# Optimization experiments

Hardware: AMD Instinct MI355X
Metric: run time of the kernel (lower is better)

The kernel has to match this reference:

```python
import jax, jax.numpy as jnp
from jax import lax
import numpy as np

D_MODEL = 1024
BATCH = 8
SEQ = 4096
DEPTH = 2

HEAD_DIM = 64
N_HEADS_FOX = 4
N_HEADS_NSA = 4
N_HEADS_SWA = 4
N_KV_SWA = 2
N_HEADS_DIL = 4
N_HEADS_MIX = N_HEADS_FOX + N_HEADS_NSA + N_HEADS_SWA + N_HEADS_DIL
D_MIX = N_HEADS_MIX * HEAD_DIM
D_FF = 2816
BLOCK = 128
NSA_CMP_LEN = 32
NSA_CMP_STRIDE = 16
NSA_CMP_HIDDEN = 128
NSA_SEL_LEN = 64
NSA_TOPN = 16
NSA_WINDOW = 512
SWA_WINDOW = 128
DIL_PAIRS = ((128, 1), (512, 4), (2048, 16))
RMS_EPS = 1e-6

IN_SPLITS = (
    ('fox_q', N_HEADS_FOX * HEAD_DIM), ('fox_k', N_HEADS_FOX * HEAD_DIM),
    ('fox_v', N_HEADS_FOX * HEAD_DIM), ('fox_f', N_HEADS_FOX),
    ('nsa_q', N_HEADS_NSA * HEAD_DIM),
    ('nsa_k_cmp', HEAD_DIM), ('nsa_v_cmp', HEAD_DIM),
    ('nsa_k_slc', HEAD_DIM), ('nsa_v_slc', HEAD_DIM),
    ('nsa_k_win', HEAD_DIM), ('nsa_v_win', HEAD_DIM),
    ('nsa_gate', 3 * N_HEADS_NSA),
    ('swa_q', N_HEADS_SWA * HEAD_DIM), ('swa_k', N_KV_SWA * HEAD_DIM), ('swa_v', N_KV_SWA * HEAD_DIM),
    ('dil_q', N_HEADS_DIL * HEAD_DIM), ('dil_k', N_HEADS_DIL * HEAD_DIM), ('dil_v', N_HEADS_DIL * HEAD_DIM),
)
D_IN = sum(w for _, w in IN_SPLITS)


def rms_norm(x, g):
    xf = x.astype(jnp.float32)
    y = xf * lax.rsqrt(jnp.mean(xf * xf, axis=-1, keepdims=True) + RMS_EPS)
    return (y * g.astype(jnp.float32)).astype(x.dtype)


def swiglu(x, w_gate, w_up, w_down):
    return (jax.nn.silu(x @ w_gate) * (x @ w_up)) @ w_down


def split_columns(z):
    parts = {}
    off = 0
    for name, w in IN_SPLITS:
        parts[name] = z[..., off:off + w]
        off += w
    return parts


def to_heads(t, n):
    b, s, _ = t.shape
    return t.reshape(b, s, n, HEAD_DIM).transpose(0, 2, 1, 3)


def alibi_slopes():
    n = N_HEADS_SWA + N_HEADS_NSA + N_HEADS_DIL
    return jnp.asarray(2.0 ** (-8.0 * np.arange(1, n + 1) / n), jnp.float32)


def masked_softmax(s, mask):
    s = jnp.where(mask, s, -jnp.inf)
    m = jnp.max(s, axis=-1, keepdims=True)
    m = jnp.where(jnp.isfinite(m), m, 0.0)
    e = jnp.where(mask, jnp.exp(s - m), 0.0)
    return e / jnp.maximum(jnp.sum(e, axis=-1, keepdims=True), 1e-30)


def banded_attention(q, k, v, max_dist, slopes):
    b, h, l, hd = q.shape
    n_prev = -(-max_dist // BLOCK)
    nb = -(-l // BLOCK)
    pad = nb * BLOCK - l
    qb = jnp.pad(q, ((0, 0), (0, 0), (0, pad), (0, 0))).reshape(b, h, nb, BLOCK, hd)

    def windows(t):
        tp = jnp.pad(t, ((0, 0), (0, 0), (n_prev * BLOCK, pad), (0, 0))).reshape(b, h, nb + n_prev, BLOCK, hd)
        return jnp.concatenate([tp[:, :, j:j + nb] for j in range(n_prev + 1)], axis=3)

    kw, vw = windows(k), windows(v)
    width = (n_prev + 1) * BLOCK
    qpos = jnp.arange(nb)[:, None, None] * BLOCK + jnp.arange(BLOCK)[None, :, None]
    kpos = jnp.arange(nb)[:, None, None] * BLOCK + jnp.arange(width)[None, None, :] - n_prev * BLOCK
    dist = qpos - kpos
    mask = (dist >= 0) & (dist <= max_dist) & (kpos >= 0)
    s = jnp.einsum('bhnqd,bhnkd->bhnqk', qb, kw).astype(jnp.float32) * (hd ** -0.5)
    s = s - slopes.astype(jnp.float32)[:, None, None, None] * dist.astype(jnp.float32)
    s = jnp.where(mask, s, -jnp.inf)
    m = jnp.max(s, axis=-1, keepdims=True)
    e = jnp.exp(s - m)
    den = jnp.sum(e, axis=-1, keepdims=True)
    out = jnp.einsum('bhnqk,bhnkd->bhnqd', (e / den).astype(v.dtype), vw)
    lse = (m + jnp.log(den))[..., 0]
    out = out.reshape(b, h, nb * BLOCK, hd)[:, :, :l]
    lse = lse.reshape(b, h, nb * BLOCK)[:, :, :l]
    return out, lse


def forgetting_attention(q, k, v, log_f):
    b, h, s_len, hd = q.shape
    c = jnp.cumsum(log_f.astype(jnp.float32), axis=-1)
    nb = s_len // BLOCK
    qb = q.reshape(b, h, nb, BLOCK, hd).transpose(2, 0, 1, 3, 4)
    cb = c.reshape(b, h, nb, BLOCK).transpose(2, 0, 1, 3)
    kpos = jnp.arange(s_len)

    def one_block(args):
        i, q_i, c_i = args
        s = jnp.einsum('bhqd,bhkd->bhqk', q_i, k).astype(jnp.float32) * (hd ** -0.5)
        s = s + c_i[..., :, None] - c[..., None, :]
        qpos = i * BLOCK + jnp.arange(BLOCK)
        s = jnp.where(kpos[None, :] <= qpos[:, None], s, -jnp.inf)
        p = jax.nn.softmax(s, axis=-1)
        return jnp.einsum('bhqk,bhkd->bhqd', p.astype(v.dtype), v)

    out = lax.map(one_block, (jnp.arange(nb), qb, cb))
    return out.transpose(1, 2, 0, 3, 4).reshape(b, h, s_len, hd)


def nsa_attention(q, k_cmp, v_cmp, k_slc, v_slc, k_win, v_win, gate_logits, cmp_pe, cmp_w1, cmp_w2, slopes):
    b, h, s_len, hd = q.shape
    scale = hd ** -0.5
    t_pos = jnp.arange(s_len)
    sl = slopes.astype(jnp.float32)

    n_chunk = s_len // NSA_CMP_STRIDE
    n_cmp = n_chunk - 1

    def compress(t, idx):
        ch = t.reshape(b, n_chunk, NSA_CMP_STRIDE, hd)
        blocks = jnp.concatenate([ch[:, :-1], ch[:, 1:]], axis=2) + cmp_pe[idx]
        hid = jax.nn.silu(jnp.einsum('bnld,lde->bne', blocks, cmp_w1[idx]))
        return hid @ cmp_w2[idx]

    kc, vc = compress(k_cmp, 0), compress(v_cmp, 1)
    cmp_start = jnp.arange(n_cmp) * NSA_CMP_STRIDE
    cmp_dist = t_pos[:, None] - (cmp_start + NSA_CMP_LEN - 1)[None, :]
    s_cmp = jnp.einsum('bhtd,bnd->bhtn', q, kc).astype(jnp.float32) * scale
    s_cmp = s_cmp - sl[:, None, None] * cmp_dist.astype(jnp.float32)
    p_cmp = masked_softmax(s_cmp, cmp_dist >= 0)
    o_cmp = jnp.einsum('bhtn,bnd->bhtd', p_cmp.astype(vc.dtype), vc)

    n_sel = s_len // NSA_SEL_LEN
    sel_start = jnp.arange(n_sel) * NSA_SEL_LEN
    overlap = ((cmp_start[:, None] <= sel_start[None, :] + NSA_SEL_LEN - 1)
               & (cmp_start[:, None] + NSA_CMP_LEN - 1 >= sel_start[None, :])).astype(jnp.float32)
    imp = jnp.einsum('bhtn,nj->btj', p_cmp, overlap)
    cur = t_pos // NSA_SEL_LEN
    jj = jnp.arange(n_sel)
    causal_sel = sel_start[None, :] <= t_pos[:, None]
    forced = (jj[None, :] == 0) | (jj[None, :] == cur[:, None]) | (jj[None, :] == cur[:, None] - 1)
    score = jnp.where(causal_sel, jnp.where(forced, jnp.inf, imp), -jnp.inf)
    n_top = min(NSA_TOPN, n_sel)
    top_val, top_idx = lax.top_k(score, n_top)
    sel_ok = top_val > -jnp.inf

    ks_blocks = k_slc.reshape(b, n_sel, NSA_SEL_LEN, hd)
    vs_blocks = v_slc.reshape(b, n_sel, NSA_SEL_LEN, hd)
    nb = s_len // BLOCK
    qb = q.reshape(b, h, nb, BLOCK, hd).transpose(2, 0, 1, 3, 4)
    ib = top_idx.reshape(b, nb, BLOCK, n_top).transpose(1, 0, 2, 3)
    okb = sel_ok.reshape(b, nb, BLOCK, n_top).transpose(1, 0, 2, 3)
    gather = jax.vmap(lambda blocks, ix: blocks[ix])
    n_keys = n_top * NSA_SEL_LEN

    def one_block(args):
        i, q_i, idx_i, ok_i = args
        kg = gather(ks_blocks, idx_i).reshape(b, BLOCK, n_keys, hd)
        vg = gather(vs_blocks, idx_i).reshape(b, BLOCK, n_keys, hd)
        kpos = (idx_i[..., None] * NSA_SEL_LEN + jnp.arange(NSA_SEL_LEN)).reshape(b, BLOCK, n_keys)
        qpos = i * BLOCK + jnp.arange(BLOCK)
        dist = qpos[None, :, None] - kpos
        mask = (dist >= 0) & jnp.repeat(ok_i, NSA_SEL_LEN, axis=-1)
        s = jnp.einsum('bhqd,bqkd->bhqk', q_i, kg).astype(jnp.float32) * scale
        s = s - sl[None, :, None, None] * dist[:, None].astype(jnp.float32)
        p = masked_softmax(s, mask[:, None])
        return jnp.einsum('bhqk,bqkd->bhqd', p.astype(vg.dtype), vg)

    o_slc = lax.map(one_block, (jnp.arange(nb), qb, ib, okb))
    o_slc = o_slc.transpose(1, 2, 0, 3, 4).reshape(b, h, s_len, hd)

    kw = jnp.broadcast_to(k_win[:, None], (b, h, s_len, hd))
    vw = jnp.broadcast_to(v_win[:, None], (b, h, s_len, hd))
    o_win, _ = banded_attention(q, kw, vw, NSA_WINDOW - 1, slopes)

    g = jax.nn.sigmoid(gate_logits).reshape(b, s_len, h, 3).transpose(0, 2, 1, 3).astype(q.dtype)
    return g[..., 0:1] * o_cmp + g[..., 1:2] * o_slc + g[..., 2:3] * o_win


def sink_window_attention(q, k, v, sinks, slopes):
    rep = q.shape[1] // k.shape[1]
    k = jnp.repeat(k, rep, axis=1)
    v = jnp.repeat(v, rep, axis=1)
    out, lse = banded_attention(q, k, v, SWA_WINDOW - 1, slopes)
    keep = jax.nn.sigmoid(lse - sinks.astype(jnp.float32)[None, :, None])
    return out * keep[..., None].astype(out.dtype)


def dilated_attention(q, k, v, slopes):
    b, h, s_len, hd = q.shape
    outs, lses = [], []
    for window, d in DIL_PAIRS:
        def strided(t):
            return t.reshape(b, h, s_len // d, d, hd).transpose(0, 1, 3, 2, 4).reshape(b, h * d, s_len // d, hd)
        o, l = banded_attention(strided(q), strided(k), strided(v), window // d, jnp.repeat(slopes, d) * d)
        outs.append(o.reshape(b, h, d, s_len // d, hd).transpose(0, 1, 3, 2, 4).reshape(b, h, s_len, hd))
        lses.append(l.reshape(b, h, d, s_len // d).transpose(0, 1, 3, 2).reshape(b, h, s_len))
    w = jax.nn.softmax(jnp.stack(lses, axis=0), axis=0)
    return jnp.einsum('gbhs,gbhsd->bhsd', w.astype(q.dtype), jnp.stack(outs, axis=0))


def hybrid_mixer(hn, w_in, fox_b_f, nsa_cmp_pe, nsa_cmp_w1, nsa_cmp_w2, swa_sinks, w_out):
    b, s_len, _ = hn.shape
    z = split_columns(hn @ w_in)
    slopes = alibi_slopes()
    sl_swa = slopes[:N_HEADS_SWA]
    sl_nsa = slopes[N_HEADS_SWA:N_HEADS_SWA + N_HEADS_NSA]
    sl_dil = slopes[N_HEADS_SWA + N_HEADS_NSA:]

    log_f = jax.nn.log_sigmoid((z['fox_f'] + fox_b_f).astype(jnp.float32)).transpose(0, 2, 1)
    o_a = forgetting_attention(to_heads(z['fox_q'], N_HEADS_FOX), to_heads(z['fox_k'], N_HEADS_FOX),
                               to_heads(z['fox_v'], N_HEADS_FOX), log_f)
    o_b = nsa_attention(to_heads(z['nsa_q'], N_HEADS_NSA), z['nsa_k_cmp'], z['nsa_v_cmp'],
                        z['nsa_k_slc'], z['nsa_v_slc'], z['nsa_k_win'], z['nsa_v_win'], z['nsa_gate'],
                        nsa_cmp_pe, nsa_cmp_w1, nsa_cmp_w2, sl_nsa)
    o_c = sink_window_attention(to_heads(z['swa_q'], N_HEADS_SWA), to_heads(z['swa_k'], N_KV_SWA),
                                to_heads(z['swa_v'], N_KV_SWA), swa_sinks, sl_swa)
    o_d = dilated_attention(to_heads(z['dil_q'], N_HEADS_DIL), to_heads(z['dil_k'], N_HEADS_DIL),
                            to_heads(z['dil_v'], N_HEADS_DIL), sl_dil)
    o = jnp.concatenate([o_a, o_b.astype(o_a.dtype), o_c.astype(o_a.dtype), o_d.astype(o_a.dtype)], axis=1)
    o = o.transpose(0, 2, 1, 3).reshape(b, s_len, D_MIX).astype(hn.dtype)
    return o @ w_out


def setup_inputs(seed: int = 0) -> dict:
    key = jax.random.key(seed)
# ... rest of the reference not shown
```

## Files before the change

### kernel.hip

```cpp
#include <hip/hip_runtime.h>
#include <cstdio>
#include <cstdint>
#include <cmath>
namespace pg8 {
#define PG8_LAS __attribute__((address_space(3)))
typedef unsigned short bf16_t;
typedef short bf16x8 __attribute__((ext_vector_type(8)));
typedef float f32x4 __attribute__((ext_vector_type(4)));
typedef unsigned u32x4 __attribute__((ext_vector_type(4)));
constexpr int BM = 256, BK = 64, HALF = 128, HTB = HALF * BK * 2  , STAGE_BYTES = 8 * HTB, NXCD = 8, WGM = 8;

__host__ __device__ __forceinline__ int lds_byte(int r, int c) { const int st = (r >> 4) * 2 + (c >> 5), rr = r & 15, cc = c & 31, ob = rr * 64 + cc * 2; return st * 1024 + (ob ^ (((ob >> 9) & 1) << 5)); }
__host__ __device__ __forceinline__ void stage_rc(int b, int& R, int& C) { const int st = b / 1024, sb = b % 1024, swz = sb ^ (((sb >> 9) & 1) << 5); R = (st >> 1) * 16 + swz / 64; C = (st & 1) * 32 + (swz % 64) / 2; }
__host__ __device__ __forceinline__ int perm32(int rho) { const int n = rho >> 4, i = rho & 15; return 8 * (i >> 2) + 4 * n + (i & 3); }

struct Unit { int pm, pn; };
struct Gemm { const bf16_t* A; const bf16_t* Bt; int M, N, K; };

struct StaticOrder {
    int nM, nN, nwg, G, c;
    __host__ __device__ void init(int M, int N, int G_, int c_) { nM = M / BM; nN = N / BM; nwg = nM * nN; G = G_; c = c_; }
    __host__ __device__ bool next(int i, Unit& u) const {
        const long L = (long)i * G + c; if (L >= nwg) return false;
        int wgid = (int)L; { const int q = nwg / NXCD, r = nwg % NXCD, xcd = wgid % NXCD, off = wgid / NXCD; wgid = (xcd < r ? xcd * (q + 1) : r * (q + 1) + (xcd - r) * q) + off; }
// ... 48 lines not shown
    static constexpr bool PERM = true, AFTER_DRAIN = false;
    const float* base; float* xout; bf16_t* XG; const float* gnext; float* ssq; float alpha;
    __device__ __forceinline__ void operator()(const f32x4 (&acc)[2][2][4][2], const Unit& u, int wr, int wc, int fr, int fq) const {
        const int row0 = u.pm * BM + wr * 64 + fr; const int col0 = u.pn * BM + wc * 32 + 8 * fq;
        f32x4 gv[2][2];
#pragma unroll
        for (int bj = 0; bj < 2; ++bj)
#pragma unroll
            for (int n = 0; n < 2; ++n) gv[bj][n] = *(const f32x4*)(gnext + col0 + bj * HALF + 4 * n);
#pragma unroll
        for (int ai = 0; ai < 2; ++ai)
#pragma unroll
            for (int m = 0; m < 4; ++m) {
                const int row = row0 + ai * HALF + m * 16; float ss = 0.f;
#pragma unroll
                for (int bj = 0; bj < 2; ++bj) {
                    const size_t off = (size_t)row * 1024 + col0 + bj * HALF;
                    const f32x4 b0 = *(const f32x4*)(base + off), b1 = *(const f32x4*)(base + off + 4);
                    const f32x4 v0 = b0 + acc[ai][bj][m][0] * alpha, v1 = b1 + acc[ai][bj][m][1] * alpha;
                    *(f32x4*)(xout + off) = v0; *(f32x4*)(xout + off + 4) = v1;
                    ss += (v0[0] * v0[0] + v0[1] * v0[1]) + (v0[2] * v0[2] + v0[3] * v0[3]) + (v1[0] * v1[0] + v1[1] * v1[1]) + (v1[2] * v1[2] + v1[3] * v1[3]);
                    const f32x4 y0 = v0 * gv[bj][0], y1 = v1 * gv[bj][1];
                    u32x4 w; w.x = cvt_pk_bf16(y0[0], y0[1]); w.y = cvt_pk_bf16(y0[2], y0[3]); w.z = cvt_pk_bf16(y1[0], y1[1]); w.w = cvt_pk_bf16(y1[2], y1[3]);
                    *(u32x4*)(XG + off) = w;
                }
                ss += __shfl_xor(ss, 16); ss += __shfl_xor(ss, 32);
                if (fq == 0) ssq[(size_t)row * 16 + u.pn * 4 + wc] = ss;
                if (m & 1) asm volatile("" ::: "memory");
            }
    }
};
struct EpiZ {
    static constexpr bool PERM = true, AFTER_DRAIN = false;
    bf16_t* Z; float* ZS; const float* ssq; int ldz;
    __device__ __forceinline__ void operator()(const f32x4 (&acc)[2][2][4][2], const Unit& u, int wr, int wc, int fr, int fq) const {
        const int row0 = u.pm * BM + wr * 64 + fr; const int col0 = u.pn * BM + wc * 32 + 8 * fq;
        const bool small = (u.pn == 10) && (wc == 0) && (fq < 2);
        float rsv[2][4]; row_rstd8(rsv, ssq, row0, fq);
#pragma unroll
        for (int ai = 0; ai < 2; ++ai)
#pragma unroll
            for (int m = 0; m < 4; ++m) {
                const int row = row0 + ai * HALF + m * 16; const float rs = rsv[ai][m];
#pragma unroll
                for (int bj = 0; bj < 2; ++bj) {
                    const f32x4 v0 = acc[ai][bj][m][0] * rs, v1 = acc[ai][bj][m][1] * rs;
                    u32x4 w; w.x = cvt_pk_bf16(v0[0], v0[1]); w.y = cvt_pk_bf16(v0[2], v0[3]); w.z = cvt_pk_bf16(v1[0], v1[1]); w.w = cvt_pk_bf16(v1[2], v1[3]);
                    *(u32x4*)(Z + (size_t)row * ldz + col0 + bj * HALF) = w;
                    if (bj == 1 && small) { *(f32x4*)(ZS + (size_t)row * 16 + 8 * fq) = v0; *(f32x4*)(ZS + (size_t)row * 16 + 8 * fq + 4) = v1; }
                }
            }
    }
};
template <class Epi, class Sched, bool ALIGN_EPI = false, bool SP2 = false>
__device__ __forceinline__ void gemm_phase(PG8_LAS unsigned char* lds, const Gemm g, const Sched& S, const Epi& E) {
    int tid_ = threadIdx.x; asm volatile("" : "+v"(tid_));
    const int tid = tid_, wid = __builtin_amdgcn_readfirstlane(tid >> 6), lane = tid & 63, wr = wid >> 2, wc = wid & 3, fr = lane & 15, fq = lane >> 4;
    const int K = g.K, nt = K / BK;
    unsigned voffA[2], voffB[2];
#pragma unroll
    for (int i = 0; i < 2; ++i) { int R, C; stage_rc(tid * 16 + i * 8192, R, C); const int Rb = Epi::PERM ? ((R & ~31) + perm32(R & 31)) : R;
        voffA[i] = (unsigned)(R * K + C) * 2u; voffB[i] = (unsigned)(Rb * K + C) * 2u; }
    const size_t kstep = (size_t)(BK * 2);
    const size_t hstep = (size_t)HALF * K * 2;
    const size_t tstep = 2 * hstep;
    const unsigned ldsw = (unsigned)wid * 1024u;
    const int aoff = lds_byte(wr * 64 + fr, fq * 8), boff = lds_byte(wc * 32 + fr, fq * 8);
#define PG8_SA(b, h) (((b) * 2 + (h)) * HTB)
#define PG8_SB(b, h) ((4 + (b) * 2 + (h)) * HTB)
#define PG8_STAGE(bufoff, gbase, voff) do { _Pragma("unroll") for (int _i = 0; _i < 2; ++_i) \
        __builtin_amdgcn_global_load_lds((const unsigned*)((const char*)(gbase) + (voff)[_i]), (PG8_LAS unsigned*)(lds + (bufoff) + ldsw + _i * 8192), 16, 0, 0); } while (0)
#define PG8_LDA(dst, b, h) do { _Pragma("unroll") for (int m = 0; m < 4; ++m) _Pragma("unroll") for (int k = 0; k < 2; ++k) dst[m][k] = *(const PG8_LAS bf16x8*)(lds + PG8_SA(b, h) + aoff + m * 2048 + k * 1024); } while (0)
#define PG8_LDB(dst, b, h) do { _Pragma("unroll") for (int n = 0; n < 2; ++n) _Pragma("unroll") for (int k = 0; k < 2; ++k) dst[n][k] = *(const PG8_LAS bf16x8*)(lds + PG8_SB(b, h) + boff + n * 2048 + k * 1024); } while (0)
#define PG8_MMA(ai, bj, At, Bt) do { __builtin_amdgcn_s_setprio(1); _Pragma("unroll") for (int m = 0; m < 4; ++m) _Pragma("unroll") for (int n = 0; n < 2; ++n) _Pragma("unroll") for (int k = 0; k < 2; ++k) \
        acc[ai][bj][m][n] = __builtin_amdgcn_mfma_f32_16x16x32_bf16(Bt[n][k], At[m][k], acc[ai][bj][m][n], 0, 0, 0); __builtin_amdgcn_s_setprio(0); } while (0)
#define PG8_WAIT_V(n) asm volatile("s_waitcnt vmcnt(" #n ")" ::: "memory")
#define PG8_WAIT_L(n) asm volatile("s_waitcnt lgkmcnt(" #n ")" ::: "memory")
#define PG8_BAR __builtin_amdgcn_s_barrier()
#define PG8_SCHED __builtin_amdgcn_sched_barrier(0)
    Unit cur, nxt; int ui = 0;
    if (!S.next(0, cur)) return;
// ... 553 lines not shown
#pragma unroll
    for (int r = 0; r < 16; ++r) s[r] = 0.f;
#pragma unroll
    for (int d0 = 0; d0 < 4; ++d0) s = __builtin_amdgcn_mfma_f32_32x32x16_bf16(kf[d0], qf[d0], s, 0, 0, 0);
    return s;
}
__device__ __forceinline__ void fa_softmax_pv(FA& st, f32x16& s, const bf16x8 (&vf)[2][2]) {
    float tmax = s[0];
#pragma unroll
    for (int r = 1; r < 16; ++r) tmax = fmaxf(tmax, s[r]);
    tmax = fmaxf(tmax, __shfl_xor(tmax, 32));
    const float mn = fmaxf(st.m, tmax);
    if (__any(mn > st.m)) {
        const float ms0 = (mn == -INFINITY) ? 0.f : mn;
        const float alpha = __builtin_amdgcn_exp2f(st.m - ms0);
        st.l *= alpha;
#pragma unroll
        for (int r = 0; r < 16; ++r) { st.o0[r] *= alpha; st.o1[r] *= alpha; }
        st.m = mn;
    }
    const float ms = (st.m == -INFINITY) ? 0.f : st.m;
    float ps = 0.f;
#pragma unroll
    for (int r = 0; r < 16; ++r) { s[r] = __builtin_amdgcn_exp2f(s[r] - ms); ps += s[r]; }
    st.l += ps;
    unsigned pk[8];
#pragma unroll
    for (int j = 0; j < 8; ++j) pk[j] = pg8::cvt_pk_bf16(s[2 * j], s[2 * j + 1]);
#pragma unroll
    for (int i = 0; i < 2; ++i) { const bf16x8 pb = __builtin_bit_cast(bf16x8, (v4u){pk[4 * i], pk[4 * i + 1], pk[4 * i + 2], pk[4 * i + 3]});
        st.o0 = __builtin_amdgcn_mfma_f32_32x32x16_bf16(vf[0][i], pb, st.o0, 0, 0, 0);
        st.o1 = __builtin_amdgcn_mfma_f32_32x32x16_bf16(vf[1][i], pb, st.o1, 0, 0, 0); }
}
__device__ __forceinline__ void fa_softmax_pv_lin(FA& st, f32x16& s, const bf16x8 (&vf)[2][2], float sc, float bias) {
    float tmax = s[0];
#pragma unroll
    for (int r = 1; r < 16; ++r) tmax = fmaxf(tmax, s[r]);
    tmax = fmaxf(tmax, __shfl_xor(tmax, 32));
    const float mn = fmaxf(st.m, tmax * sc + bias);
    if (__any(mn > st.m)) {
        const float alpha = __builtin_amdgcn_exp2f(st.m - mn);
        st.l *= alpha;
#pragma unroll
        for (int r = 0; r < 16; ++r) { st.o0[r] *= alpha; st.o1[r] *= alpha; }
        st.m = mn;
    }
    const float bb = bias - st.m;
    float ps = 0.f;
#pragma unroll
    for (int r = 0; r < 16; ++r) { s[r] = __builtin_amdgcn_exp2f(s[r] * sc + bb); ps += s[r]; }
    st.l += ps;
    unsigned pk[8];
#pragma unroll
    for (int j = 0; j < 8; ++j) pk[j] = pg8::cvt_pk_bf16(s[2 * j], s[2 * j + 1]);
#pragma unroll
    for (int i = 0; i < 2; ++i) { const bf16x8 pb = __builtin_bit_cast(bf16x8, (v4u){pk[4 * i], pk[4 * i + 1], pk[4 * i + 2], pk[4 * i + 3]});
        st.o0 = __builtin_amdgcn_mfma_f32_32x32x16_bf16(vf[0][i], pb, st.o0, 0, 0, 0);
        st.o1 = __builtin_amdgcn_mfma_f32_32x32x16_bf16(vf[1][i], pb, st.o1, 0, 0, 0); }
}
struct FTile { bf16x8 k[4]; bf16x8 ka; };
struct VTile { bf16x8 v[2][2]; };
struct RangeIt { int tlo, thi, tfull;
    __device__ __forceinline__ int first() const { return tlo <= thi ? tlo : -1; }
    __device__ __forceinline__ int next(int t) const { return t < thi ? t + 1 : -1; }
    __device__ __forceinline__ bool masked(int t) const { return t < tfull || t == thi; }
    __device__ __forceinline__ bool block_ok(int t) const { return t >= tfull && t + 5 < thi; }
    __device__ __forceinline__ int clampt(int t) const { return t < thi ? t : thi; } };
template <bool CK, bool FRAG, bool VFRAG, class F, class It> __device__ __forceinline__ void fa_stream(FA& st, const bf16x8 (&qf)[4], const bf16* Kb, size_t kstride, const bf16* vtl, size_t vstride, const bf16* cka, const It& it, int r32, int hi, F f) {
    int ta = it.first(); if (ta < 0) return;
    int tb = it.next(ta), tc = tb >= 0 ? it.next(tb) : -1;
    FTile T0, T1, T2; VTile V0, V1;
    bf16x8 qa;
#pragma unroll
    for (int j = 0; j < 8; ++j) qa[j] = (short)((hi == 0 && j < 3) ? 0x3F80 : 0);
#define FA_LOAD(T, t_) do { if (FRAG) { _Pragma("unroll") for (int d0_ = 0; d0_ < 4; ++d0_) T.k[d0_] = *(const bf16x8*)(Kb + (size_t)(t_) * 2048 + ((d0_ * 2 + hi) * 32 + r32) * 8); } \
        else load_frag4(T.k, Kb + (size_t)((t_) * 32 + r32) * kstride, hi); \
        if (CK) { T.ka = *(const bf16x8*)(cka + (size_t)((t_) * 32 + r32) * 8); } } while (0)
#define FA_LOADV(V, t_) do { if (VFRAG) { _Pragma("unroll") for (int u_ = 0; u_ < 4; ++u_) V.v[u_ >> 1][u_ & 1] = *(const bf16x8*)(vtl + (size_t)(t_) * 2048 + ((u_ * 2 + hi) * 32 + r32) * 8); } \
        else load_vfrag(V.v, vtl + (t_) * 32, vstride); } while (0)
#define FA_STEP(T, V, t_) do { f32x16 s_ = qk_tile(T.k, qf); const int k0_ = (t_) * 32; \
        if (CK) { bf16x8 ka_ = T.ka; if (hi) { _Pragma("unroll") for (int j = 0; j < 8; ++j) ka_[j] = 0; } s_ = __builtin_amdgcn_mfma_f32_32x32x16_bf16(ka_, qa, s_, 0, 0, 0); } \
        f.begin_tile(k0_); if (f.tile_masked(it.masked(t_))) { _Pragma("unroll") for (int r = 0; r < 16; ++r) { const int key_ = k0_ + crow(r, hi); s_[r] = f.valid(key_) ? f.plain(key_, s_[r]) : -INFINITY; } } \
        else { _Pragma("unroll") for (int r = 0; r < 16; ++r) s_[r] = f.plain(k0_ + crow(r, hi), s_[r]); } \
        fa_softmax_pv(st, s_, V.v); } while (0)
    const int tsafe = ta;
#define CL(t_) ((t_) >= 0 ? (t_) : tsafe)
    FA_LOADV(V0, ta); FA_LOAD(T0, ta); FA_LOAD(T1, CL(tb));
#define FA_STEP_U(T, V, t_) do { f32x16 s_ = qk_tile(T.k, qf); const int k0_ = (t_) * 32; \
        if (CK) { bf16x8 ka_ = T.ka; if (hi) { _Pragma("unroll") for (int j = 0; j < 8; ++j) ka_[j] = 0; } s_ = __builtin_amdgcn_mfma_f32_32x32x16_bf16(ka_, qa, s_, 0, 0, 0); } \
        f.begin_tile(k0_); if (F::LINEAR) fa_softmax_pv_lin(st, s_, V.v, C2S, f.lin_bias()); \
        else { _Pragma("unroll") for (int r = 0; r < 16; ++r) s_[r] = f.plain(k0_ + crow(r, hi), s_[r]); fa_softmax_pv(st, s_, V.v); } } while (0)
#pragma unroll 1
    while (it.block_ok(ta)) {
        FA_LOADV(V1, ta + 1); FA_LOAD(T2, ta + 2); FA_STEP_U(T0, V0, ta);
        FA_LOADV(V0, ta + 2); FA_LOAD(T0, ta + 3); FA_STEP_U(T1, V1, ta + 1);
        FA_LOADV(V1, ta + 3); FA_LOAD(T1, ta + 4); FA_STEP_U(T2, V0, ta + 2);
        FA_LOADV(V0, ta + 4); FA_LOAD(T2, ta + 5); FA_STEP_U(T0, V1, ta + 3);
        FA_LOADV(V1, ta + 5); FA_LOAD(T0, it.clampt(ta + 6)); FA_STEP_U(T1, V0, ta + 4);
        FA_LOADV(V0, it.clampt(ta + 6)); FA_LOAD(T1, it.clampt(ta + 7)); FA_STEP_U(T2, V1, ta + 5);
        ta += 6;
    }
    tb = it.next(ta); tc = tb >= 0 ? it.next(tb) : -1;
#undef FA_STEP_U
#pragma unroll 1
    for (;;) {
        FA_LOADV(V1, CL(tb)); FA_LOAD(T2, CL(tc));
        FA_STEP(T0, V0, ta); if (tb < 0) break; ta = tc >= 0 ? it.next(tc) : -1;
        FA_LOADV(V0, CL(tc)); FA_LOAD(T0, CL(ta));
        FA_STEP(T1, V1, tb); if (tc < 0) break; tb = ta >= 0 ? it.next(ta) : -1;
        FA_LOADV(V1, CL(ta)); FA_LOAD(T1, CL(tb));
        FA_STEP(T2, V0, tc); if (ta < 0) break; tc = tb >= 0 ? it.next(tb) : -1;
        FA_LOADV(V0, CL(tb)); FA_LOAD(T2, CL(tc));
        FA_STEP(T0, V1, ta); if (tb < 0) break; ta = tc >= 0 ? it.next(tc) : -1;
        FA_LOADV(V1, CL(tc)); FA_LOAD(T0, CL(ta));
        FA_STEP(T1, V0, tb); if (tc < 0) break; tb = ta >= 0 ? it.next(ta) : -1;
        FA_LOADV(V0, CL(ta)); FA_LOAD(T1, CL(tb));
        FA_STEP(T2, V1, tc); if (ta < 0) break; tc = tb >= 0 ? it.next(tb) : -1;
    }
#undef CL
#undef FA_LOADV
#undef FA_LOAD
#undef FA_STEP
}
__device__ __forceinline__ void store_ot_bf16(bf16* orow, const f32x16& o0, const f32x16& o1, float sc, int hi) {
#pragma unroll
    for (int a4 = 0; a4 < 4; ++a4) {
        u32x2_t w0, w1;
        w0.x = pg8::cvt_pk_bf16(o0[4 * a4] * sc, o0[4 * a4 + 1] * sc); w0.y = pg8::cvt_pk_bf16(o0[4 * a4 + 2] * sc, o0[4 * a4 + 3] * sc);
        w1.x = pg8::cvt_pk_bf16(o1[4 * a4] * sc, o1[4 * a4 + 1] * sc); w1.y = pg8::cvt_pk_bf16(o1[4 * a4 + 2] * sc, o1[4 * a4 + 3] * sc);
        *(u32x2_t*)(orow + 8 * a4 + 4 * hi) = w0; *(u32x2_t*)(orow + 32 + 8 * a4 + 4 * hi) = w1;
    }
}
struct BandF { int qi, maxd; float slope2;
    static constexpr bool LINEAR = false;
    __device__ __forceinline__ float lin_bias() const { return 0.f; }
    __device__ __forceinline__ void begin_tile(int) {}
    __device__ __forceinline__ bool tile_masked(bool m) const { return m; }
    __device__ __forceinline__ float plain(int key, float raw) const { return raw * C2S - slope2 * (float)(qi - key); }
    __device__ __forceinline__ bool valid(int key) const { const int dist = qi - key; return dist >= 0 && dist <= maxd; } };
__device__ __forceinline__ int band_tfull(int i0, int maxd) { const int x = i0 + 31 - maxd; return x <= 0 ? 0 : (x + 31) >> 5; }

__device__ __forceinline__ void p4_vt_item(CArgsP a, int it, LAS unsigned short* scr  , int lane_in) {
    int lane = lane_in; asm volatile("" : "+v"(lane));
    const int ct = 6 + it % 6, tt = it / 6; const int b = tt >> 6, t0 = (tt & 63) * 64;
    const int scol = ct < 4 ? ZV_FOX + ct * 64 : (ct == 4 ? ZVS : (ct == 5 ? ZVW : (ct < 8 ? ZV_SWA + (ct - 6) * 64 : ZV_DIL + (ct - 8) * 64)));
    const bf16* Z = (const bf16*)(a->ws + WS_ZH);
    { const v4u* src = (const v4u*)(Z + ((size_t)b * SEQ + t0 + lane) * ZP + scol);
#pragma unroll
      for (int i = 0; i < 8; ++i) { const v4u w = src[i]; LAS unsigned* d = (LAS unsigned*)(scr + lane * 66 + 8 * i); d[0] = w.x; d[1] = w.y; d[2] = w.z; d[3] = w.w; } }
    asm volatile("s_waitcnt lgkmcnt(0)" ::: "memory");
    unsigned v[64];
#pragma unroll
    for (int t = 0; t < 64; ++t) v[t] = scr[t * 66 + lane];
    asm volatile("s_waitcnt lgkmcnt(0)" ::: "memory");
    if (ct < 8) {
        bf16* dst = (bf16*)(a->ws + WS_VT_SWA);
        const int ncol = 128; const int c = (ct - 6) * 64 + lane;
        v4u* o = (v4u*)(dst + ((size_t)b * ncol + c) * SEQ + t0);
#pragma unroll
        for (int i = 0; i < 8; ++i) o[i] = (v4u){v[8 * i] | (v[8 * i + 1] << 16), v[8 * i + 2] | (v[8 * i + 3] << 16), v[8 * i + 4] | (v[8 * i + 5] << 16), v[8 * i + 6] | (v[8 * i + 7] << 16)};
    } else {
        const int c = (ct - 8) * 64 + lane; bf16* base = (bf16*)(a->ws + WS_VT_DIL) + ((size_t)b * 256 + c) * SEQ;
        { v4u* o = (v4u*)(base + t0);
#pragma unroll
          for (int i = 0; i < 8; ++i) o[i] = (v4u){v[8 * i] | (v[8 * i + 1] << 16), v[8 * i + 2] | (v[8 * i + 3] << 16), v[8 * i + 4] | (v[8 * i + 5] << 16), v[8 * i + 6] | (v[8 * i + 7] << 16)}; }
        { bf16* b1 = base + (size_t)BATCH * 256 * SEQ;
#pragma unroll
          for (int r = 0; r < 4; ++r) { v4u* o = (v4u*)(b1 + r * (SEQ / 4) + t0 / 4);
#pragma unroll
              for (int i = 0; i < 2; ++i) o[i] = (v4u){v[4 * (8 * i) + r] | (v[4 * (8 * i + 1) + r] << 16), v[4 * (8 * i + 2) + r] | (v[4 * (8 * i + 3) + r] << 16),
                                                       v[4 * (8 * i + 4) + r] | (v[4 * (8 * i + 5) + r] << 16), v[4 * (8 * i + 6) + r] | (v[4 * (8 * i + 7) + r] << 16)}; } }
        { bf16* b2 = base + (size_t)2 * BATCH * 256 * SEQ;
#pragma unroll
          for (int r = 0; r < 16; ++r) { u32x2_t w; w.x = v[r] | (v[16 + r] << 16); w.y = v[32 + r] | (v[48 + r] << 16); *(u32x2_t*)(b2 + r * (SEQ / 16) + t0 / 16) = w; } }
    }
}

__device__ __forceinline__ void p4_kfrag_item(CArgsP a, int it, int lane_in) {
    int lane = lane_in; asm volatile("" : "+v"(lane));
    const int slot = it % 6, tt = it / 6; const int b = tt >> 7, T = tt & 127, r32 = lane & 31, hi = lane >> 5;
    const int col = slot < 4 ? ZK_FOX + slot * 64 : (slot == 4 ? ZKS : ZKW);
    const bf16* src = (const bf16*)(a->ws + WS_ZH) + ((size_t)b * SEQ + T * 32 + r32) * ZP + col + hi * 8;
    bf16* dst = (bf16*)(a->ws + (slot < 4 ? WS_KF_FOX : (slot == 4 ? WS_KF_NS : WS_KF_NW))) + ((size_t)(slot < 4 ? b * 4 + slot : b) * 128 + T) * 2048 + (hi * 32 + r32) * 8;
#pragma unroll
    for (int d0 = 0; d0 < 4; ++d0) *(v4u*)(dst + d0 * 512) = *(const v4u*)(src + d0 * 16);
}
__device__ __forceinline__ void p4_vfrag_item(CArgsP a, int it, LAS unsigned short* scr  , int lane_in) {
    int lane = lane_in; asm volatile("" : "+v"(lane));
    const int slot = it % 6, tt = it / 6; const int b = tt >> 7, T = tt & 127, r32 = lane & 31, hi = lane >> 5;
    const int col = slot < 4 ? ZV_FOX + slot * 64 : (slot == 4 ? ZVS : ZVW);
    { const v4u* src = (const v4u*)((const bf16*)(a->ws + WS_ZH) + ((size_t)b * SEQ + T * 32 + r32) * ZP + col + hi * 32);
#pragma unroll
      for (int i = 0; i < 4; ++i) { const v4u w = src[i]; LAS unsigned* d = (LAS unsigned*)(scr + r32 * 66 + hi * 32 + 8 * i); d[0] = w.x; d[1] = w.y; d[2] = w.z; d[3] = w.w; } }
    asm volatile("s_waitcnt lgkmcnt(0)" ::: "memory");
    bf16* dst = (bf16*)(a->ws + (slot < 4 ? WS_VF_FOX : (slot == 4 ? WS_VF_NS : WS_VF_NW))) + ((size_t)(slot < 4 ? b * 4 + slot : b) * 128 + T) * 2048 + (hi * 32 + r32) * 8;
#pragma unroll
    for (int dh = 0; dh < 2; ++dh)
#pragma unroll
        for (int i = 0; i < 2; ++i) { unsigned v[8];
#pragma unroll
            for (int j = 0; j < 8; ++j) v[j] = scr[(16 * i + 4 * hi + (j & 3) + 8 * (j >> 2)) * 66 + dh * 32 + r32];
            *(v4u*)(dst + (dh * 2 + i) * 512) = (v4u){v[0] | (v[1] << 16), v[2] | (v[3] << 16), v[4] | (v[5] << 16), v[6] | (v[7] << 16)}; }
    asm volatile("s_waitcnt lgkmcnt(0)" ::: "memory");
}

__device__ __forceinline__ void p4_vfrag2_item(CArgsP a, int it, LAS unsigned short* scr  , int lane_in) {
    int lane = lane_in; asm volatile("" : "+v"(lane));
    const int T = it & 127, b = (it >> 7) & 7, slot = it >> 10, r32 = lane & 31, hi = lane >> 5;
    int col, dd, sl; bf16* dst;
    if (slot < 2) { col = ZV_SWA + slot * 64; dd = 1; sl = SEQ; dst = (bf16*)(a->ws + WS_VT_SWA) + ((size_t)(b * 2 + slot) * 128 + T) * 2048; }
    else { const int g = (slot - 2) >> 2, h = (slot - 2) & 3; col = ZV_DIL + h * 64; dd = g == 0 ? 1 : (g == 1 ? 4 : 16); sl = SEQ / dd; dst = (bf16*)(a->ws + WS_VT_DIL) + ((size_t)(g * 32 + b * 4 + h) * 128 + T) * 2048; }
    const int p = T * 32 + r32, r = p / sl, j = p % sl, tok = r + dd * j;
    { const v4u* src = (const v4u*)((const bf16*)(a->ws + WS_ZH) + ((size_t)b * SEQ + tok) * ZP + col + hi * 32);
#pragma unroll
      for (int i = 0; i < 4; ++i) { const v4u w = src[i]; LAS unsigned* d = (LAS unsigned*)(scr + r32 * 66 + hi * 32 + 8 * i); d[0] = w.x; d[1] = w.y; d[2] = w.z; d[3] = w.w; } }
    asm volatile("s_waitcnt lgkmcnt(0)" ::: "memory");
    dst += (hi * 32 + r32) * 8;
#pragma unroll
    for (int dh = 0; dh < 2; ++dh)
#pragma unroll
        for (int i = 0; i < 2; ++i) { unsigned v[8];
#pragma unroll
            for (int jj = 0; jj < 8; ++jj) v[jj] = scr[(16 * i + 4 * hi + (jj & 3) + 8 * (jj >> 2)) * 66 + dh * 32 + r32];
            *(v4u*)(dst + (dh * 2 + i) * 512) = (v4u){v[0] | (v[1] << 16), v[2] | (v[3] << 16), v[4] | (v[5] << 16), v[6] | (v[7] << 16)}; }
    asm volatile("s_waitcnt lgkmcnt(0)" ::: "memory");
}

struct FoxF { int tq; float cq2;
    static constexpr bool LINEAR = true;
    __device__ __forceinline__ float lin_bias() const { return cq2; }
    __device__ __forceinline__ void begin_tile(int) {}
    __device__ __forceinline__ bool tile_masked(bool m) const { return m; }
    __device__ __forceinline__ float plain(int, float raw) const { return raw * C2S + cq2; }
    __device__ __forceinline__ bool valid(int key) const { return key <= tq; } };
__device__ __forceinline__ void fa_fox_item(CArgsP a, int bh, int qt, int lane_in) {
    int lane = lane_in; asm volatile("" : "+v"(lane));
    const int b = bh >> 2, h = bh & 3, r32 = lane & 31, hi = lane >> 5; const int tq = qt * 32 + r32; const size_t rowb = (size_t)b * SEQ;
    const bf16* Z = (const bf16*)(a->ws + WS_ZH); const float* c = (const float*)(a->ws + WS_CUM) + (size_t)bh * SEQ;
    bf16x8 qf[4]; load_frag4(qf, Z + (rowb + tq) * ZP + ZQ_FOX + h * 64, hi);
    FA st; fa_init(st);
    const bf16* vtl = (const bf16*)(a->ws + WS_VF_FOX) + (size_t)bh * 128 * 2048;
    fa_stream<true, true, true>(st, qf, (const bf16*)(a->ws + WS_KF_FOX) + (size_t)bh * 128 * 2048, (size_t)ZP, vtl, (size_t)SEQ, (const bf16*)(a->ws + WS_CKA) + (size_t)bh * SEQ * 8, RangeIt{0, qt, 0}, r32, hi, FoxF{tq, c[tq] * LOG2E});
    const float l = st.l + __shfl_xor(st.l, 32);
    store_ot_bf16((bf16*)(a->ws + WS_O) + (rowb + tq) * DM + h * 64, st.o0, st.o1, 1.0f / l, hi);
}
__device__ __forceinline__ void fa_swa_item(CArgsP a, int l_, int it, int lane_in) {
    int lane = lane_in; asm volatile("" : "+v"(lane));
    const int qt = it & 127, bh = it >> 7; const int b = bh >> 2, h = bh & 3, kvh = h >> 1, r32 = lane & 31, hi = lane >> 5; const int tq = qt * 32 + r32; const size_t rowb = (size_t)b * SEQ;
    const bf16* Z = (const bf16*)(a->ws + WS_ZH);
    bf16x8 qf[4]; load_frag4(qf, Z + (rowb + tq) * ZP + ZQ_SWA + h * 64, hi);
    FA st; fa_init(st);
    const bf16* vtl = (const bf16*)(a->ws + WS_VT_SWA) + (size_t)(b * 2 + kvh) * 128 * 2048;
    int tlo = (qt * 32 - 127); tlo = tlo < 0 ? 0 : tlo >> 5;
    fa_stream<false, false, true>(st, qf, Z + rowb * ZP + ZK_SWA + kvh * 64, (size_t)ZP, vtl, (size_t)SEQ, nullptr, RangeIt{tlo, qt, band_tfull(qt * 32, 127)}, r32, hi, BandF{tq, 127, alibi_slope(h) * LOG2E});
    const float l = st.l + __shfl_xor(st.l, 32);
    const float lse = (st.m + __log2f(l)) * LN2F; const float keep = sigmoidf_(lse - a->in[11][l_ * 4 + h]);
    store_ot_bf16((bf16*)(a->ws + WS_O) + (rowb + tq) * DM + (8 + h) * 64, st.o0, st.o1, keep / l, hi);
}
__device__ __forceinline__ void fa_dil_item(CArgsP a, int it, int lane_in) {
    int lane = lane_in; asm volatile("" : "+v"(lane));
    const int pt = it & 127, bh = (it >> 7) & 31, g = it >> 12; const int b = bh >> 2, h = bh & 3, r32 = lane & 31, hi = lane >> 5; const size_t rowb = (size_t)b * SEQ;
    const int dd = g == 0 ? 1 : (g == 1 ? 4 : 16); const int sl = SEQ / dd;
    const int p0 = pt * 32; const int r = p0 / sl, j0 = p0 % sl; const int qt = j0 >> 5; const int qi = j0 + r32; const int t = r + dd * qi;
// ... 65 lines not shown
#undef CMP_P1
#undef CMP_P2
        if (nt > 0 && nt < 8 && hi == 0) imps[r32 * 65 + 8 * nt] = carry;
        const float g0 = sigmoidf_(ZS[(rowb + tq) * 16 + 4 + h * 3 + 0]);
        store_ot_bf16((bf16*)(a->ws + WS_OCB) + (rowb + tq) * 256 + h * 64, o0, o1, g0, hi);
    }
    asm volatile("s_waitcnt lgkmcnt(0)" ::: "memory");
}
__device__ __forceinline__ void fa_cmp_topk(CArgsP a, int b, int qt, LAS float* imps, LAS unsigned long long* kl  , int tok0, int ntok, int lane_in) {
    int lane = lane_in; asm volatile("" : "+v"(lane));
    unsigned long long mymask = 0ull; const int curb = qt >> 1;
    const bool causal = lane <= curb; const bool forced = (lane == 0) || (lane == curb) || (lane == curb - 1);
    if (curb < 16) { if (lane < ntok) ((unsigned long long*)(a->ws + WS_MASK))[(size_t)b * SEQ + qt * 32 + tok0 + lane] = (2ull << curb) - 1ull; return; }
    for (int tt = tok0; tt < tok0 + ntok; tt += 2) {
        const float impA = (imps[tt * 65 + lane] + imps[2080 + tt * 65 + lane]) + (imps[2 * 2080 + tt * 65 + lane] + imps[3 * 2080 + tt * 65 + lane]);
        const float impB = (imps[(tt + 1) * 65 + lane] + imps[2080 + (tt + 1) * 65 + lane]) + (imps[2 * 2080 + (tt + 1) * 65 + lane] + imps[3 * 2080 + (tt + 1) * 65 + lane]);
        const unsigned long long keyA = causal ? (((unsigned long long)(forced ? 0x7f800000u : __float_as_uint(impA)) << 32) | (unsigned)(63 - lane)) : 0ull;
        const unsigned long long keyB = causal ? (((unsigned long long)(forced ? 0x7f800000u : __float_as_uint(impB)) << 32) | (unsigned)(63 - lane)) : 0ull;
        kl[lane] = keyA; kl[64 + lane] = keyB;
        int rankA = 0, rankB = 0;
#pragma unroll 2
        for (int jj = 0; jj <= curb; jj += 2) { const v4u twoA = *(const LAS v4u*)(kl + jj), twoB = *(const LAS v4u*)(kl + 64 + jj);
            const unsigned long long a0 = ((unsigned long long)twoA.y << 32) | twoA.x, a1 = ((unsigned long long)twoA.w << 32) | twoA.z;
            const unsigned long long b0 = ((unsigned long long)twoB.y << 32) | twoB.x, b1 = ((unsigned long long)twoB.w << 32) | twoB.z;
            rankA += (a0 > keyA) ? 1 : 0; rankA += (a1 > keyA) ? 1 : 0; rankB += (b0 > keyB) ? 1 : 0; rankB += (b1 > keyB) ? 1 : 0; }
        const unsigned long long mkA = __ballot(rankA < 16 && causal), mkB = __ballot(rankB < 16 && causal);
        if (lane == tt - tok0) mymask = mkA;
        if (lane == tt + 1 - tok0) mymask = mkB;
    }
    if (lane < ntok) ((unsigned long long*)(a->ws + WS_MASK))[(size_t)b * SEQ + qt * 32 + tok0 + lane] = mymask;
    asm volatile("s_waitcnt lgkmcnt(0)" ::: "memory");
}
struct SlcF { int tq; unsigned long long mask; float slope2; bool bit;
    static constexpr bool LINEAR = false;
    __device__ __forceinline__ float lin_bias() const { return 0.f; }
    __device__ __forceinline__ void begin_tile(int k0) { bit = (mask >> (k0 >> 6)) & 1ull; }
    __device__ __forceinline__ bool tile_masked(bool diag) const { return diag || !__all(bit); }
    __device__ __forceinline__ float plain(int key, float raw) const { return raw * C2S - slope2 * (float)(tq - key); }
    __device__ __forceinline__ bool valid(int key) const { return bit && key <= tq; } };
struct SlcIt { unsigned long long um; int qt;
    __device__ __forceinline__ int first() const { return um ? 2 * (int)__builtin_ctzll(um) : -1; }
    __device__ __forceinline__ int next(int t) const { if ((t & 1) == 0 && t + 1 <= qt) return t + 1; const int j = t >> 1; if (j >= 63) return -1; const unsigned long long rem = um >> (j + 1); return rem ? 2 * (j + 1 + (int)__builtin_ctzll(rem)) : -1; }
    __device__ __forceinline__ bool masked(int t) const { return t == qt; }
    __device__ __forceinline__ bool block_ok(int) const { return false; }
    __device__ __forceinline__ int clampt(int t) const { return t; } };
__device__ __forceinline__ void fa_nsa_item(CArgsP a, int bh, int qt, int lane_in) {
    int lane = lane_in; asm volatile("" : "+v"(lane));
    const int b = bh >> 2, h = bh & 3, r32 = lane & 31, hi = lane >> 5; const int tq = qt * 32 + r32; const size_t rowb = (size_t)b * SEQ;
    const bf16* Z = (const bf16*)(a->ws + WS_ZH); const float* ZS = (const float*)(a->ws + WS_ZS);
    const float slope2 = alibi_slope(4 + h) * LOG2E;
    bf16x8 qf[4]; load_frag4(qf, Z + (rowb + tq) * ZP + ZQ_NSA + h * 64, hi);
    const unsigned long long mask = ((const unsigned long long*)(a->ws + WS_MASK))[rowb + tq];
    const float g1 = sigmoidf_(ZS[(rowb + tq) * 16 + 4 + h * 3 + 1]), g2 = sigmoidf_(ZS[(rowb + tq) * 16 + 4 + h * 3 + 2]);
    const bf16* oc = (const bf16*)(a->ws + WS_OCB) + (rowb + tq) * 256 + h * 64; bf16* ob = (bf16*)(a->ws + WS_O) + (rowb + tq) * DM + (4 + h) * 64;
    {
        FA st; fa_init(st);
        const bf16* vtl = (const bf16*)(a->ws + WS_VF_NS) + (size_t)b * 128 * 2048; const bf16* Kb = (const bf16*)(a->ws + WS_KF_NS) + (size_t)b * 128 * 2048;
        const SlcF f{tq, mask, slope2, false};
        const int curb = qt >> 1; unsigned long long um = 0ull;
        for (int j = 0; j <= curb; ++j) if (__any((mask >> j) & 1ull)) um |= 1ull << j;
        fa_stream<false, true, true>(st, qf, Kb, (size_t)ZP, vtl, (size_t)SEQ, nullptr, SlcIt{um, qt}, r32, hi, f);
        const float l = st.l + __shfl_xor(st.l, 32); const float sc = g1 / fmaxf(l, 1e-30f);
        store_ot_bf16(ob, st.o0, st.o1, sc, hi);
    }
    asm volatile("" ::: "memory");
    {
        FA st; fa_init(st);
        const bf16* vtl = (const bf16*)(a->ws + WS_VF_NW) + (size_t)b * 128 * 2048;
// ... 88 lines not shown
    (void)ZH; (void)XG; (void)OB; (void)SSQ; (void)ZS; (void)X; int ln = threadIdx.x; asm volatile("" : "+v"(ln)); ln &= 63;
__global__ void __launch_bounds__(NTHR, 2) fwd_megakernel(Args a_unused) {
    extern __shared__ __attribute__((aligned(16))) unsigned char lds_raw[];
    LAS unsigned char* lds = (LAS unsigned char*)lds_raw;
    const int wave = __builtin_amdgcn_readfirstlane(threadIdx.x >> 6);
    const int G = gridDim.x, gw = blockIdx.x * NWAVES + wave, NGW = G * NWAVES;
    const int vcu = (G % 8 == 0) ? (int)(blockIdx.x % 8) * (G / 8) + (int)(blockIdx.x / 8) : (int)blockIdx.x;
    const int gv = vcu * NWAVES + wave;

    if (threadIdx.x < 2) ((LAS unsigned*)(lds + LDS_BARST))[threadIdx.x] = 0u;
    __syncthreads();
    { CArgsP bp_ = (CArgsP)__builtin_amdgcn_kernarg_segment_ptr(); (void)xcd_barrier_post((unsigned*)(bp_->ws + WS_BAR), (volatile LAS unsigned*)(lds + LDS_BARST)); }
    for (int rp = 0; rp < REP_PRO; ++rp)
    { PHASE_ARGS(); prologue(a, lds, gw, NGW, wave, ln); }
    cg::this_grid().sync();

    for (int l = 0; l < DEPTH; ++l) {
        const size_t wlo = WS_W + (size_t)l * LAYER_W;
#if GSEL & 1
        for (int rep = 0; rep < REP_G1; ++rep)
        { PHASE_ARGS(); pg8::Gemm g{XG, (const bf16*)(ws + wlo + OFF_WGU1), M, NGU, DM}; pg8::StaticOrder S; S.init(M, NGU, G, (int)blockIdx.x);
          pg8::EpiSwiglu E{ZH, SSQ, DFF};
          pg8::gemm_phase<pg8::EpiSwiglu, pg8::StaticOrder, true, true>(lds, g, S, E); }
#endif
        GRID_BAR();
#if GSEL & 2
        { PHASE_ARGS(); pg8::Gemm g{ZH, (const bf16*)(ws + wlo + OFF_WD1), M, DM, DFF}; pg8::StaticOrder S; S.init(M, DM, G, (int)blockIdx.x);
          pg8::EpiResid E{l == 0 ? a->in[0] : X, X, XG, a->in[5] + l * DM, SSQ, 0.5f};
          pg8::gemm_phase<pg8::EpiResid, pg8::StaticOrder, true, true>(lds, g, S, E); }
#endif
        GRID_BAR();
#if GSEL & 4
        { PHASE_ARGS(); pg8::Gemm g{XG, (const bf16*)(ws + wlo + OFF_WIN), M, ZP, DM}; pg8::StaticOrder S; S.init(M, ZP, G, (int)blockIdx.x);
          pg8::EpiZ E{ZH, ZS, SSQ, ZP};
          pg8::gemm_phase<pg8::EpiZ, pg8::StaticOrder, true, true>(lds, g, S, E); }
#endif
        GRID_BAR();
        for (int rep = 0; rep < REP_P4; ++rep) {
        { PHASE_ARGS();
          for (int it = blockIdx.x; it < 32 + 256; it += G) { if (it < 32) p4_cumsum(a, l, lds, it); else p4_compress(a, l, lds, it - 32); }
          for (int it = gw; it < 14336; it += NGW) p4_vfrag2_item(a, it, (LAS unsigned short*)(lds + wave * 16640), ln);
          for (int it = gw; it < 6144; it += NGW) { p4_kfrag_item(a, it, ln); p4_vfrag_item(a, it, (LAS unsigned short*)(lds + wave * 16640), ln); }
#if !FA_DIL
          for (int it = gw; it < 6144; it += NGW) p4_dil_item(a, it, ln);
#endif
#if !FA_SWA
          for (int it = gw; it < 2048; it += NGW) p4_swa_item(a, l, it, ln);
#endif
        }
        GRID_BAR(); }
        for (int rep = 0; rep < REP_P5; ++rep) {
        { PHASE_ARGS();
#if FA_FOX
          for (int rp = 0; rp < REP_FOX; ++rp)
          for (int i = gv; i < 2048; i += NGW) { fa_fox_item(a, i >> 6, 127 - (i & 63), ln); fa_fox_item(a, i >> 6, i & 63, ln); }
#else
          for (int it = gw; it < 2048; it += NGW) p5_fox_item(a, it, ln);
#endif
#if FA_CMP
          for (int rp = 0; rp < REP_CMP; ++rp)
          for (int rd = vcu; rd < 256; rd += G) {
              const int cb = rd >> 5, ck = rd & 31, slot = wave >> 1, hp = wave & 1;
#define CMP_QT(s_) ((s_) == 0 ? ck : ((s_) == 1 ? 63 - ck : ((s_) == 2 ? 64 + ck : 127 - ck)))
              const int cqt = CMP_QT(slot);
              LAS float* imps = (LAS float*)(lds + slot * 4 * 8320);
              for (int rq = 0; rq < REP_CPASS; ++rq)
              { const int hh = wave & 3, s1 = wave < 4 ? 3 : 2, s2 = wave < 4 ? 0 : 1;
                fa_cmp_passes(a, cb, CMP_QT(s1), hh, hh + 1, (LAS float*)(lds + (s1 * 4 + hh) * 8320), ln);
                fa_cmp_passes(a, cb, CMP_QT(s2), hh, hh + 1, (LAS float*)(lds + (s2 * 4 + hh) * 8320), ln); }
#undef CMP_QT
              __syncthreads();
              for (int rq = 0; rq < REP_CTOPK; ++rq) fa_cmp_topk(a, cb, cqt, imps, (LAS unsigned long long*)(lds + 133120 + wave * 1024), 16 * hp, 16, ln);
              __syncthreads();
          }
#else
// ... 80 lines not shown
```

Before: 4.108 ms.

## Write FoX K fragments directly from input-projection epilogue, drop linear softmax path

The input-projection GEMM epilogue now scatters the FoX K columns (tile column 1) straight into the fragment-swizzled KF buffer instead of writing them to Z. The separate p4 kfrag pass then only has to repack the two NSA K slots, so it does a third of the items. This removes one read and one write of the FoX K data. The specialized linear-bias softmax path for FoX is also removed and FoX now goes through the generic per-element plain() path, which may add per-element ALU work in the FoX attention loop.

Result: no change. 4.081 ms (-0.6%).

```diff
diff --git a/kernel.hip b/kernel.hip
--- a/kernel.hip
+++ b/kernel.hip
@@ -104,7 +104,7 @@
 };
 struct EpiZ {
     static constexpr bool PERM = true, AFTER_DRAIN = false;
-    bf16_t* Z; float* ZS; const float* ssq; int ldz;
+    bf16_t* Z; float* ZS; const float* ssq; int ldz; bf16_t* KF;
     __device__ __forceinline__ void operator()(const f32x4 (&acc)[2][2][4][2], const Unit& u, int wr, int wc, int fr, int fq) const {
         const int row0 = u.pm * BM + wr * 64 + fr; const int col0 = u.pn * BM + wc * 32 + 8 * fq;
         const bool small = (u.pn == 10) && (wc == 0) && (fq < 2);
@@ -118,7 +118,9 @@
                 for (int bj = 0; bj < 2; ++bj) {
                     const f32x4 v0 = acc[ai][bj][m][0] * rs, v1 = acc[ai][bj][m][1] * rs;
                     u32x4 w; w.x = cvt_pk_bf16(v0[0], v0[1]); w.y = cvt_pk_bf16(v0[2], v0[3]); w.z = cvt_pk_bf16(v1[0], v1[1]); w.w = cvt_pk_bf16(v1[2], v1[3]);
-                    *(u32x4*)(Z + (size_t)row * ldz + col0 + bj * HALF) = w;
+                    if (u.pn == 1) { const int cc = bj * HALF + wc * 32 + 8 * fq, tk = row & 4095;
+                        *(u32x4*)(KF + ((size_t)(((row >> 12) * 4 + (cc >> 6)) * 128 + (tk >> 5)) * 2048) + ((((cc & 63) >> 3) * 32 + (tk & 31)) * 8)) = w; }
+                    else *(u32x4*)(Z + (size_t)row * ldz + col0 + bj * HALF) = w;
                     if (bj == 1 && small) { *(f32x4*)(ZS + (size_t)row * 16 + 8 * fq) = v0; *(f32x4*)(ZS + (size_t)row * 16 + 8 * fq + 4) = v1; }
                 }
             }
@@ -738,32 +740,6 @@
         st.o0 = __builtin_amdgcn_mfma_f32_32x32x16_bf16(vf[0][i], pb, st.o0, 0, 0, 0);
         st.o1 = __builtin_amdgcn_mfma_f32_32x32x16_bf16(vf[1][i], pb, st.o1, 0, 0, 0); }
 }
-__device__ __forceinline__ void fa_softmax_pv_lin(FA& st, f32x16& s, const bf16x8 (&vf)[2][2], float sc, float bias) {
-    float tmax = s[0];
-#pragma unroll
-    for (int r = 1; r < 16; ++r) tmax = fmaxf(tmax, s[r]);
-    tmax = fmaxf(tmax, __shfl_xor(tmax, 32));
-    const float mn = fmaxf(st.m, tmax * sc + bias);
-    if (__any(mn > st.m)) {
-        const float alpha = __builtin_amdgcn_exp2f(st.m - mn);
-        st.l *= alpha;
-#pragma unroll
-        for (int r = 0; r < 16; ++r) { st.o0[r] *= alpha; st.o1[r] *= alpha; }
-        st.m = mn;
-    }
-    const float bb = bias - st.m;
-    float ps = 0.f;
-#pragma unroll
-    for (int r = 0; r < 16; ++r) { s[r] = __builtin_amdgcn_exp2f(s[r] * sc + bb); ps += s[r]; }
-    st.l += ps;
-    unsigned pk[8];
-#pragma unroll
-    for (int j = 0; j < 8; ++j) pk[j] = pg8::cvt_pk_bf16(s[2 * j], s[2 * j + 1]);
-#pragma unroll
-    for (int i = 0; i < 2; ++i) { const bf16x8 pb = __builtin_bit_cast(bf16x8, (v4u){pk[4 * i], pk[4 * i + 1], pk[4 * i + 2], pk[4 * i + 3]});
-        st.o0 = __builtin_amdgcn_mfma_f32_32x32x16_bf16(vf[0][i], pb, st.o0, 0, 0, 0);
-        st.o1 = __builtin_amdgcn_mfma_f32_32x32x16_bf16(vf[1][i], pb, st.o1, 0, 0, 0); }
-}
 struct FTile { bf16x8 k[4]; bf16x8 ka; };
 struct VTile { bf16x8 v[2][2]; };
 struct RangeIt { int tlo, thi, tfull;
@@ -794,8 +770,8 @@
     FA_LOADV(V0, ta); FA_LOAD(T0, ta); FA_LOAD(T1, CL(tb));
 #define FA_STEP_U(T, V, t_) do { f32x16 s_ = qk_tile(T.k, qf); const int k0_ = (t_) * 32; \
         if (CK) { bf16x8 ka_ = T.ka; if (hi) { _Pragma("unroll") for (int j = 0; j < 8; ++j) ka_[j] = 0; } s_ = __builtin_amdgcn_mfma_f32_32x32x16_bf16(ka_, qa, s_, 0, 0, 0); } \
-        f.begin_tile(k0_); if (F::LINEAR) fa_softmax_pv_lin(st, s_, V.v, C2S, f.lin_bias()); \
-        else { _Pragma("unroll") for (int r = 0; r < 16; ++r) s_[r] = f.plain(k0_ + crow(r, hi), s_[r]); fa_softmax_pv(st, s_, V.v); } } while (0)
+        f.begin_tile(k0_); _Pragma("unroll") for (int r = 0; r < 16; ++r) s_[r] = f.plain(k0_ + crow(r, hi), s_[r]); \
+        fa_softmax_pv(st, s_, V.v); } while (0)
 #pragma unroll 1
     while (it.block_ok(ta)) {
         FA_LOADV(V1, ta + 1); FA_LOAD(T2, ta + 2); FA_STEP_U(T0, V0, ta);
@@ -838,8 +814,6 @@
     }
 }
 struct BandF { int qi, maxd; float slope2;
-    static constexpr bool LINEAR = false;
-    __device__ __forceinline__ float lin_bias() const { return 0.f; }
     __device__ __forceinline__ void begin_tile(int) {}
     __device__ __forceinline__ bool tile_masked(bool m) const { return m; }
     __device__ __forceinline__ float plain(int key, float raw) const { return raw * C2S - slope2 * (float)(qi - key); }
@@ -884,8 +858,8 @@
 
 __device__ __forceinline__ void p4_kfrag_item(CArgsP a, int it, int lane_in) {
     int lane = lane_in; asm volatile("" : "+v"(lane));
-    const int slot = it % 6, tt = it / 6; const int b = tt >> 7, T = tt & 127, r32 = lane & 31, hi = lane >> 5;
-    const int col = slot < 4 ? ZK_FOX + slot * 64 : (slot == 4 ? ZKS : ZKW);
+    const int slot = 4 + (it & 1), tt = it >> 1; const int b = tt >> 7, T = tt & 127, r32 = lane & 31, hi = lane >> 5;
+    const int col = slot == 4 ? ZKS : ZKW;
     const bf16* src = (const bf16*)(a->ws + WS_ZH) + ((size_t)b * SEQ + T * 32 + r32) * ZP + col + hi * 8;
     bf16* dst = (bf16*)(a->ws + (slot < 4 ? WS_KF_FOX : (slot == 4 ? WS_KF_NS : WS_KF_NW))) + ((size_t)(slot < 4 ? b * 4 + slot : b) * 128 + T) * 2048 + (hi * 32 + r32) * 8;
 #pragma unroll
@@ -933,8 +907,6 @@
 }
 
 struct FoxF { int tq; float cq2;
-    static constexpr bool LINEAR = true;
-    __device__ __forceinline__ float lin_bias() const { return cq2; }
     __device__ __forceinline__ void begin_tile(int) {}
     __device__ __forceinline__ bool tile_masked(bool m) const { return m; }
     __device__ __forceinline__ float plain(int, float raw) const { return raw * C2S + cq2; }
@@ -1066,8 +1038,6 @@
     asm volatile("s_waitcnt lgkmcnt(0)" ::: "memory");
 }
 struct SlcF { int tq; unsigned long long mask; float slope2; bool bit;
-    static constexpr bool LINEAR = false;
-    __device__ __forceinline__ float lin_bias() const { return 0.f; }
     __device__ __forceinline__ void begin_tile(int k0) { bit = (mask >> (k0 >> 6)) & 1ull; }
     __device__ __forceinline__ bool tile_masked(bool diag) const { return diag || !__all(bit); }
     __device__ __forceinline__ float plain(int key, float raw) const { return raw * C2S - slope2 * (float)(tq - key); }
@@ -1222,7 +1192,7 @@
         GRID_BAR();
 #if GSEL & 4
         { PHASE_ARGS(); pg8::Gemm g{XG, (const bf16*)(ws + wlo + OFF_WIN), M, ZP, DM}; pg8::StaticOrder S; S.init(M, ZP, G, (int)blockIdx.x);
-          pg8::EpiZ E{ZH, ZS, SSQ, ZP};
+          pg8::EpiZ E{ZH, ZS, SSQ, ZP, (bf16*)(ws + WS_KF_FOX)};
           pg8::gemm_phase<pg8::EpiZ, pg8::StaticOrder, true, true>(lds, g, S, E); }
 #endif
         GRID_BAR();
@@ -1230,7 +1200,8 @@
         { PHASE_ARGS();
           for (int it = blockIdx.x; it < 32 + 256; it += G) { if (it < 32) p4_cumsum(a, l, lds, it); else p4_compress(a, l, lds, it - 32); }
           for (int it = gw; it < 14336; it += NGW) p4_vfrag2_item(a, it, (LAS unsigned short*)(lds + wave * 16640), ln);
-          for (int it = gw; it < 6144; it += NGW) { p4_kfrag_item(a, it, ln); p4_vfrag_item(a, it, (LAS unsigned short*)(lds + wave * 16640), ln); }
+          for (int it = gw; it < 2048; it += NGW) p4_kfrag_item(a, it, ln);
+          for (int it = gw; it < 6144; it += NGW) p4_vfrag_item(a, it, (LAS unsigned short*)(lds + wave * 16640), ln);
 #if !FA_DIL
           for (int it = gw; it < 6144; it += NGW) p4_dil_item(a, it, ln);
 #endif
```
